# Kernel optimization log

Measured on AMD Instinct MI355X. Metric: run time of the kernel, lower is better.

## Reference

```python
import jax, jax.numpy as jnp
from jax import lax
import numpy as np

D_MODEL = 2048
BATCH = 1
SEQ = 8192
DEPTH = 4

HEAD_DIM = 128
ROPE_THETA = 10000.0
Q_CHUNK = 128
LN_EPS = 1e-5
RMS_EPS = 1e-6

MOBA_HEADS = 4
MOBA_BLOCK = 256
MOBA_TOPK = 3

MLA_HEADS = 4
MLA_Q_RANK = 512
MLA_KV_RANK = 512
MLA_NOPE = 128
MLA_ROPE = 64
MLA_V = 128

NSA_HEADS = 4
NSA_CMP_STRIDE = 16
NSA_CMP_LEN = 2 * NSA_CMP_STRIDE
NSA_SEL_BLOCK = 64
NSA_SEL_TOPK = 16
NSA_WINDOW = 512
NSA_BRANCH_KV = 6

DSA_HEADS = 4
DSA_IDX_HEADS = 16
DSA_IDX_DIM = 64
DSA_TOPK = 256

MEM_LEN = 256
MEM_HEADS = 4

D_FF = 5632
D_MIX = (MOBA_HEADS + MLA_HEADS + NSA_HEADS + DSA_HEADS) * HEAD_DIM
DN_ALPHA = (2 * DEPTH) ** 0.25
DN_BETA = (8 * DEPTH) ** -0.25

IN_SIZES = (
    MOBA_HEADS * HEAD_DIM, MOBA_HEADS * HEAD_DIM, MOBA_HEADS * HEAD_DIM,
    MLA_Q_RANK, MLA_KV_RANK, MLA_ROPE,
    NSA_HEADS * HEAD_DIM, NSA_BRANCH_KV * HEAD_DIM, 3 * NSA_HEADS,
    DSA_HEADS * HEAD_DIM, DSA_HEADS * HEAD_DIM, DSA_HEADS * HEAD_DIM,
    DSA_IDX_HEADS * DSA_IDX_DIM, DSA_IDX_DIM, DSA_IDX_HEADS,
)
D_IN = sum(IN_SIZES)


def layer_norm(x, g, b):
    xf = x.astype(jnp.float32)
    mu = jnp.mean(xf, -1, keepdims=True)
    var = jnp.mean(jnp.square(xf - mu), -1, keepdims=True)
    return ((xf - mu) * lax.rsqrt(var + LN_EPS) * g + b).astype(x.dtype)


def rms_norm(x, g):
    xf = x.astype(jnp.float32)
    return (xf * lax.rsqrt(jnp.mean(xf * xf, -1, keepdims=True) + RMS_EPS) * g).astype(x.dtype)


def rope(x, pos):
    d = x.shape[-1]
    inv = ROPE_THETA ** (-jnp.arange(0, d, 2, dtype=jnp.float32) / d)
    ang = pos.astype(jnp.float32)[..., None] * inv
    cos, sin = jnp.cos(ang)[:, :, None, :], jnp.sin(ang)[:, :, None, :]
    x1, x2 = jnp.split(x.astype(jnp.float32), 2, axis=-1)
    return jnp.concatenate([x1 * cos - x2 * sin, x1 * sin + x2 * cos], -1).astype(x.dtype)


def masked_softmax(logits, mask):
    lf = jnp.where(mask, logits.astype(jnp.float32), -jnp.inf)
    m = jnp.max(lf, -1, keepdims=True)
    m = jnp.where(jnp.isfinite(m), m, 0.0)
    e = jnp.where(mask, jnp.exp(lf - m), 0.0)
    s = jnp.sum(e, -1, keepdims=True)
    return e / jnp.where(s > 0, s, 1.0)


def to_chunks(t):
    b, s = t.shape[:2]
    return jnp.moveaxis(t.reshape((b, s // Q_CHUNK, Q_CHUNK) + t.shape[2:]), 1, 0)


def from_chunks(t):
    t = jnp.moveaxis(t, 0, 1)
    return t.reshape((t.shape[0], -1) + t.shape[3:])


def swiglu(x, w_gu, w_down):
    g, u = jnp.split(x @ w_gu, 2, axis=-1)
    return (jax.nn.silu(g) * u) @ w_down


def moba_attention(q, k, v, pos):
    B, S, H, D = q.shape
    q, k = rope(q, pos), rope(k, pos)
    nb = -(-S // MOBA_BLOCK)
    pad = ((0, 0), (0, nb * MOBA_BLOCK - S), (0, 0), (0, 0))
    kb = jnp.pad(k, pad).reshape(B, nb, MOBA_BLOCK, H, D).transpose(0, 3, 1, 2, 4)
    vb = jnp.pad(v, pad).reshape(B, nb, MOBA_BLOCK, H, D).transpose(0, 3, 1, 2, 4)
    k_mean = jnp.mean(kb.astype(jnp.float32), axis=3)
    n_sel = min(MOBA_TOPK, nb - 1)
    scale = D ** -0.5
    b_ix = jnp.arange(B)[:, None, None, None]
    h_ix = jnp.arange(H)[None, :, None, None]

    def block(args):
        qc, c = args
        qc = qc.transpose(0, 2, 1, 3)
        qpos = c * Q_CHUNK + jnp.arange(Q_CHUNK)
        cur = qpos[0] // MOBA_BLOCK
        k_own = lax.dynamic_index_in_dim(kb, cur, axis=2, keepdims=False)
        v_own = lax.dynamic_index_in_dim(vb, cur, axis=2, keepdims=False)
        own_pos = cur * MOBA_BLOCK + jnp.arange(MOBA_BLOCK)
        logits = [jnp.einsum('bhqd,bhkd->bhqk', qc, k_own)]
        masks = [jnp.broadcast_to(own_pos[None, :] <= qpos[:, None], (B, H, Q_CHUNK, MOBA_BLOCK))]
        if n_sel > 0:
            gate = jnp.einsum('bhqd,bhnd->bhqn', qc.astype(jnp.float32), k_mean)
            gate = jnp.where(jnp.arange(nb) < cur, gate, -jnp.inf)
            _, idx = lax.top_k(gate, n_sel)
            k_sel = kb[b_ix, h_ix, idx]
            v_sel = vb[b_ix, h_ix, idx]
            logits.append(jnp.einsum('bhqd,bhqnkd->bhqnk', qc, k_sel).reshape(B, H, Q_CHUNK, n_sel * MOBA_BLOCK))
            sel_ok = jnp.broadcast_to((idx < cur)[..., None], idx.shape + (MOBA_BLOCK,))
            masks.append(sel_ok.reshape(B, H, Q_CHUNK, n_sel * MOBA_BLOCK))
        p = masked_softmax(jnp.concatenate(logits, -1) * scale, jnp.concatenate(masks, -1)).astype(v.dtype)
        out = jnp.einsum('bhqk,bhkd->bqhd', p[..., :MOBA_BLOCK], v_own)
        if n_sel > 0:
            p_sel = p[..., MOBA_BLOCK:].reshape(B, H, Q_CHUNK, n_sel, MOBA_BLOCK)
            out = out + jnp.einsum('bhqnk,bhqnkd->bqhd', p_sel, v_sel)
        return out

    out = lax.map(block, (to_chunks(q), jnp.arange(S // Q_CHUNK)))
    return from_chunks(out).reshape(B, S, H * D)


def mla_attention(c_q, c_kv, k_rope, g_cq, g_ckv, w_uq, w_ukv, pos):
    B, S, _ = c_q.shape
    q = (rms_norm(c_q, g_cq) @ w_uq).reshape(B, S, MLA_HEADS, MLA_NOPE + MLA_ROPE)
    q_nope, q_rope = q[..., :MLA_NOPE], rope(q[..., MLA_NOPE:], pos)
    kv = (rms_norm(c_kv, g_ckv) @ w_ukv).reshape(B, S, MLA_HEADS, MLA_NOPE + MLA_V)
    k_nope, v = kv[..., :MLA_NOPE], kv[..., MLA_NOPE:]
    k_r = rope(k_rope[:, :, None, :], pos)[:, :, 0]
    scale = (MLA_NOPE + MLA_ROPE) ** -0.5
    kpos = jnp.arange(S)

    def block(args):
        qn, qr, c = args
        qpos = c * Q_CHUNK + jnp.arange(Q_CHUNK)
        logits = (jnp.einsum('bqhd,bkhd->bhqk', qn, k_nope) + jnp.einsum('bqhd,bkd->bhqk', qr, k_r)) * scale
        p = masked_softmax(logits, kpos[None, :] <= qpos[:, None]).astype(v.dtype)
        return jnp.einsum('bhqk,bkhd->bqhd', p, v)

    out = lax.map(block, (to_chunks(q_nope), to_chunks(q_rope), jnp.arange(S // Q_CHUNK)))
    return from_chunks(out).reshape(B, S, MLA_HEADS * MLA_V)


def nsa_attention(q, kv, gate_logits, cmp_pe, cmp_w1, cmp_w2, pos):
    B, S, H, D = q.shape
    k_cmp, v_cmp, k_slc, v_slc, k_win, v_win = (kv[:, :, i] for i in range(NSA_BRANCH_KV))
    scale = D ** -0.5
    t_pos = jnp.arange(S)

    n_cmp = S // NSA_CMP_STRIDE - 1

    def compress(t, i):
        tw = t.reshape(B, S // NSA_CMP_STRIDE, NSA_CMP_STRIDE, D)
        blocks = jnp.concatenate([tw[:, :-1], tw[:, 1:]], axis=2) + cmp_pe[i]
        return jax.nn.gelu(blocks.reshape(B, n_cmp, NSA_CMP_LEN * D) @ cmp_w1[i]) @ cmp_w2[i]

    kc, vc = compress(k_cmp, 0), compress(v_cmp, 1)
    cmp_end = jnp.arange(n_cmp) * NSA_CMP_STRIDE + NSA_CMP_LEN - 1
    p_cmp = masked_softmax(jnp.einsum('bshd,bnd->bhsn', q, kc) * scale, cmp_end[None, :] <= t_pos[:, None])
    o_cmp = jnp.einsum('bhsn,bnd->bshd', p_cmp.astype(vc.dtype), vc)

    ratio = NSA_SEL_BLOCK // NSA_CMP_STRIDE
    lead = NSA_CMP_LEN // NSA_CMP_STRIDE - 1
    n_blk = S // NSA_SEL_BLOCK
    pp = jnp.pad(jnp.sum(p_cmp, axis=1), ((0, 0), (0, 0), (lead, ratio * n_blk - n_cmp)))
    imp = sum(pp[..., r:r + ratio * n_blk:ratio] for r in range(ratio + lead))
    blk = jnp.arange(n_blk)
    cur = (t_pos // NSA_SEL_BLOCK)[:, None]
    forced = (blk == 0) | (blk == cur) | (blk == cur - 1)
    imp = jnp.where(blk > cur, -jnp.inf, jnp.where(forced, jnp.inf, imp))
    k_top = min(NSA_SEL_TOPK, n_blk)
    _, sel_idx = lax.top_k(imp, k_top)
    sel_valid = sel_idx <= cur

    q_r = rope(q, pos)
    k_slc = rope(k_slc[:, :, None], pos)[:, :, 0]
    k_win = rope(k_win[:, :, None], pos)[:, :, 0]
    ksb = k_slc.reshape(B, n_blk, NSA_SEL_BLOCK, D)
    vsb = v_slc.reshape(B, n_blk, NSA_SEL_BLOCK, D)
    kwp = jnp.pad(k_win, ((0, 0), (NSA_WINDOW, 0), (0, 0)))
    vwp = jnp.pad(v_win, ((0, 0), (NSA_WINDOW, 0), (0, 0)))
    b_ix = jnp.arange(B)[:, None, None]

    def block(args):
        qc, idx, valid, c = args
        qpos = c * Q_CHUNK + jnp.arange(Q_CHUNK)
        k_sel = ksb[b_ix, idx].reshape(B, Q_CHUNK, k_top * NSA_SEL_BLOCK, D)
        v_sel = vsb[b_ix, idx].reshape(B, Q_CHUNK, k_top * NSA_SEL_BLOCK, D)
        kpos = (idx[..., None] * NSA_SEL_BLOCK + jnp.arange(NSA_SEL_BLOCK)).reshape(B, Q_CHUNK, -1)
        m_sel = (kpos <= qpos[None, :, None]) & jnp.repeat(valid, NSA_SEL_BLOCK, axis=-1)
        p = masked_softmax(jnp.einsum('bqhd,bqkd->bhqk', qc, k_sel) * scale, m_sel[:, None])
        o_slc = jnp.einsum('bhqk,bqkd->bqhd', p.astype(v_sel.dtype), v_sel)
        start = c * Q_CHUNK
        k_w = lax.dynamic_slice_in_dim(kwp, start, NSA_WINDOW + Q_CHUNK, axis=1)
        v_w = lax.dynamic_slice_in_dim(vwp, start, NSA_WINDOW + Q_CHUNK, axis=1)
        wpos = start - NSA_WINDOW + jnp.arange(NSA_WINDOW + Q_CHUNK)
        diff = qpos[:, None] - wpos[None, :]
        m_win = (wpos[None, :] >= 0) & (diff >= 0) & (diff < NSA_WINDOW)
        p = masked_softmax(jnp.einsum('bqhd,bkd->bhqk', qc, k_w) * scale, m_win)
        o_win = jnp.einsum('bhqk,bkd->bqhd', p.astype(v_w.dtype), v_w)
        return o_slc, o_win

    o_slc, o_win = lax.map(block, (to_chunks(q_r), to_chunks(sel_idx), to_chunks(sel_valid), jnp.arange(S // Q_CHUNK)))
    o_slc, o_win = from_chunks(o_slc), from_chunks(o_win)
    g = jax.nn.sigmoid(gate_logits.astype(jnp.float32)).reshape(B, S, H, 3).astype(q.dtype)
    out = g[..., 0:1] * o_cmp + g[..., 1:2] * o_slc + g[..., 2:3] * o_win
    return out.reshape(B, S, H * D)


# ... rest of the reference not shown
```

## Files before the change

kernel.hip:

```cpp
#include <hip/hip_runtime.h>
#include <cstdio>
#include <cstdint>

#ifndef PROBE_P0
#define PROBE_P0 1
#endif
#ifndef USE_FA
#define USE_FA 1
#endif
#ifndef FA_MASK
#define FA_MASK 0x1f
#endif
#ifndef MK_STEP_LAUNCHES
#define MK_STEP_LAUNCHES 0
#endif

#define GAS __attribute__((address_space(1)))
#define LAS __attribute__((address_space(3)))
typedef _Float16 h16;
typedef _Float16 half8 __attribute__((ext_vector_type(8)));
typedef _Float16 half4 __attribute__((ext_vector_type(4)));
typedef _Float16 half2v __attribute__((ext_vector_type(2)));
typedef float f32x4 __attribute__((ext_vector_type(4)));
typedef float f32x2 __attribute__((ext_vector_type(2)));
typedef unsigned u32x4 __attribute__((ext_vector_type(4)));
typedef unsigned long long u64;

constexpr int S = 8192, DM = 2048, DFF = 5632, DEPTH = 4, MEMLEN = 256;
// ... 48 lines not shown
constexpr size_t WS_DK   = WS_DQ + 4 * HEADBUF;
constexpr size_t WS_DV   = WS_DK + 4 * HEADBUF;
constexpr size_t WS_IQ   = WS_DV + 4 * HEADBUF;
constexpr size_t WS_IK   = WS_IQ + (size_t)S * 1024 * 2;
constexpr size_t WS_SSQQ = WS_IK + (size_t)S * 64 * 2;
constexpr size_t WS_SSQKV = WS_SSQQ + (size_t)S * 8 * 4;
constexpr size_t WS_YK   = WS_SSQKV + (size_t)S * 8 * 4;
constexpr size_t WS_YV   = WS_YK + (size_t)4 * 512 * 256 * 4;
constexpr size_t WS_KC   = WS_YV + (size_t)4 * 512 * 256 * 4;
constexpr size_t WS_VC   = WS_KC + (size_t)512 * 128 * 4;
constexpr size_t WS_CBIAS = WS_VC + (size_t)512 * 128 * 4;
constexpr size_t WS_KMEAN = WS_CBIAS + (size_t)DEPTH * 2 * 128 * 4;
constexpr size_t WS_MOBASEL = WS_KMEAN + (size_t)4 * 32 * 128 * 4;
constexpr size_t WS_OCMP = WS_MOBASEL + (size_t)S * 16 * 4;
constexpr size_t WS_NSASEL = WS_OCMP + (size_t)S * 512 * 4;
constexpr size_t WS_NSAMASK = WS_NSASEL + (size_t)S * 16 * 4;
constexpr size_t WS_DSALIST = WS_NSAMASK + (size_t)S * 4 * 4;
constexpr size_t WS_DSAMASK = WS_DSALIST + (size_t)S * 256 * 4;
constexpr size_t WS_OMIX = WS_DSAMASK + (size_t)S * 128 * 8;
constexpr size_t WS_MQ   = WS_OMIX + (size_t)S * DM * 2;
constexpr size_t WS_MO   = WS_MQ + 4 * HEADBUF;
constexpr size_t WS_KC16 = WS_MO + (size_t)S * 512 * 2;
constexpr size_t WS_VC16 = WS_KC16 + (size_t)512 * 128 * 2;
constexpr size_t WS_LNG = WS_VC16 + (size_t)512 * 128 * 2;
constexpr size_t WS_LNB = WS_LNG + (size_t)16 * DM * 4;
constexpr size_t WS_W2C = WS_LNB + (size_t)16 * DM * 4;
constexpr size_t WS_SCORES = al256(WS_W2C + (size_t)8 * 128 * 128 * 4);
constexpr size_t WS_END  = WS_SCORES + (size_t)S * S * 4;

constexpr int CW_TMO = 0, CW_CODE = 1, CW_BAR = 4096;

constexpr int RING_BYTES = 131072;
constexpr int LDSCTL_OFF = RING_BYTES, MISC_OFF = LDSCTL_OFF + 320;
constexpr int LDS_BYTES = 147456;

#define RLX_AGENT __ATOMIC_RELAXED, __HIP_MEMORY_SCOPE_AGENT
#define LDS_WAIT() asm volatile("s_waitcnt lgkmcnt(0)" ::: "memory")
#define VM_WAIT() asm volatile("s_waitcnt vmcnt(0)" ::: "memory")

__device__ const double ROPE_INV[64] = {
1.0, 0.8659643233600653, 0.7498942093324559, 0.6493816315762113,
0.5623413251903491, 0.4869675251658631, 0.4216965034285822, 0.3651741272548377,
0.31622776601683794, 0.27384196342643613, 0.23713737056616552, 0.2053525026457146,
0.1778279410038923, 0.1539926526059492, 0.1333521432163324, 0.11547819846894582,
0.1, 0.08659643233600653, 0.07498942093324558, 0.06493816315762113,
0.05623413251903491, 0.04869675251658631, 0.042169650342858224, 0.03651741272548377,
0.03162277660168379, 0.027384196342643614, 0.023713737056616554, 0.02053525026457146,
// ... 557 lines not shown
    const float p = valid ? __expf(lg - mn) : 0.f;
    a.l = a.l * alpha + wave_sum(p); a.o0 *= alpha; a.o1 *= alpha; a.m = mn;
    u64 mask = __ballot(valid);
    while (mask) { const int j = __builtin_ctzll(mask); mask &= mask - 1;
        const float pj = __builtin_bit_cast(float, __builtin_amdgcn_readlane(__builtin_bit_cast(int, p), j)); const int kj = __builtin_amdgcn_readlane(key, j);
        const half2v v = *(const half2v*)(V + (size_t)kj * ldv + 2 * lane);
        a.o0 += pj * (float)v[0]; a.o1 += pj * (float)v[1]; }
}
__device__ __forceinline__ void load_q(LAS float* qs, const h16* q, int nd, int lane) {
    for (int i = lane; i < nd / 2; i += 64) { const half2v v = *(const half2v*)(q + 2 * i); qs[2 * i] = (float)v[0]; qs[2 * i + 1] = (float)v[1]; }
    LDS_WAIT(); asm volatile("" ::: "memory");
}
__device__ __forceinline__ void store_o(h16* dst, const AttnAcc& a, int lane) {
    const float inv = a.l > 0.f ? 1.0f / a.l : 0.f; half2v o; o[0] = (h16)(a.o0 * inv); o[1] = (h16)(a.o1 * inv); *(half2v*)(dst + 2 * lane) = o;
}
#define WAVE_ITEMS(it, total) for (int it = blockIdx.x * NWAVES + F.wave; it < (total); it += F.G * NWAVES)
constexpr float SC128 = 0.08838834764831845f, SC192 = 0.07216878364870323f;

__device__ __forceinline__ void moba_kmean_phase(Frame& F, int slot) { int lane = F.lane; asm volatile("" : "+v"(lane));
    const int it = slot * 8 + F.wave, h = it >> 5, n = it & 31; const h16* k = (const h16*)(F.ws + WS_AK + (size_t)h * HEADBUF) + (size_t)n * 256 * 128 + 2 * lane;
    float s0 = 0.f, s1 = 0.f;
#pragma unroll 16
    for (int r = 0; r < 256; ++r) { const half2v v = *(const half2v*)(k + (size_t)r * 128); s0 += (float)v[0]; s1 += (float)v[1]; }
    float* o = (float*)(F.ws + WS_KMEAN) + (size_t)it * 128 + 2 * lane; o[0] = s0 * (1.f / 256.f); o[1] = s1 * (1.f / 256.f);
}
__device__ __forceinline__ float gelu_tanh(float x) { const float u = 0.7978845608028654f * (x + 0.044715f * x * x * x); return 0.5f * x * (1.0f + tanhf(u)); }
__device__ __forceinline__ void nsa_cmp2_phase(Frame& F, int l) { int lane = F.lane; asm volatile("" : "+v"(lane));
    LAS float* hs = (LAS float*)(F.lds + F.wave * 16384);
    WAVE_ITEMS(it, 2 * 511) { const int br = it / 511, i = it % 511;
        const float* Y = (const float*)(F.ws + (br ? WS_YV : WS_YK)); const float* cb = (const float*)(F.ws + WS_CBIAS) + (l * 2 + br) * 128;
        const float* w2 = (const float*)(F.ws + WS_W2C) + (size_t)(l * 2 + br) * 128 * 128;
#pragma unroll
        for (int e = 0; e < 2; ++e) { const int n = lane + 64 * e; float a = cb[n];
#pragma unroll
            for (int ks = 0; ks < 4; ++ks) a += Y[(size_t)ks * 512 * 256 + (size_t)i * 256 + n] + Y[(size_t)ks * 512 * 256 + (size_t)(i + 1) * 256 + 128 + n];
            hs[n] = gelu_tanh(a); }
        LDS_WAIT(); asm volatile("" ::: "memory");
        float o0 = 0.f, o1 = 0.f;
        for (int k = 0; k < 128; ++k) { const float hv = hs[k]; o0 += hv * w2[k * 128 + lane]; o1 += hv * w2[k * 128 + 64 + lane]; }
        float* o = (float*)(F.ws + (br ? WS_VC : WS_KC)) + (size_t)i * 128; o[lane] = o0; o[64 + lane] = o1;
        h16* o16 = (h16*)(F.ws + (br ? WS_VC16 : WS_KC16)) + (size_t)i * 128; o16[lane] = (h16)o0; o16[64 + lane] = (h16)o1;
        if (i == 510) { o16[128 + lane] = (h16)0.f; o16[192 + lane] = (h16)0.f; }
        LDS_WAIT(); asm volatile("" ::: "memory"); }
}
__device__ __forceinline__ void moba_gate_phase(Frame& F) { int lane = F.lane; asm volatile("" : "+v"(lane));
    WAVE_ITEMS(it, S * 4) { const int t = it >> 2, h = it & 3, cur = t >> 8;
        int* sel = (int*)(F.ws + WS_MOBASEL) + (size_t)t * 16 + h * 4;
        const int n = lane & 31; float g = -__builtin_inff();
        if (n < cur) { const h16* q = (const h16*)(F.ws + WS_AQ + (size_t)h * HEADBUF) + (size_t)t * 128; const float* km = (const float*)(F.ws + WS_KMEAN) + (size_t)(h * 32 + n) * 128;
            float a = 0.f;
            for (int d = 0; d < 128; d += 8) { const half8 qv = *(const half8*)(q + d); const f32x4 k0 = *(const f32x4*)(km + d), k1 = *(const f32x4*)(km + d + 4);
                a += (float)qv[0] * k0[0] + (float)qv[1] * k0[1] + (float)qv[2] * k0[2] + (float)qv[3] * k0[3] + (float)qv[4] * k1[0] + (float)qv[5] * k1[1] + (float)qv[6] * k1[2] + (float)qv[7] * k1[3]; }
            g = a; }
        if (lane >= 32) g = -__builtin_inff();
#pragma unroll
        for (int r = 0; r < 3; ++r) { const float mx = wave_max(g); int idx = -1;
            if (mx > -__builtin_inff()) { const u64 bm = __ballot(g == mx); idx = __builtin_ctzll(bm); if (lane == idx) g = -__builtin_inff(); }
            if (lane == 0) sel[r] = idx; }
    }
}
__device__ __forceinline__ void dsa_score_phase(Frame& F) { int lane = F.lane; asm volatile("" : "+v"(lane));
// ... 69 lines not shown
          for (int r = 0; r < 5; ++r) im += pp[4 * b + r];
          v0 = (b > cur) ? -__builtin_inff() : ((b == 0 || b == cur || b == cur - 1) ? __builtin_inff() : im); }
        { const int b = lane + 64; float im = 0.f;
#pragma unroll
          for (int r = 0; r < 5; ++r) im += pp[4 * b + r];
          v1 = (b > cur) ? -__builtin_inff() : ((b == cur || b == cur - 1) ? __builtin_inff() : im); }
        int* sel = (int*)(F.ws + WS_NSASEL) + (size_t)t * 16; unsigned m0 = 0, m1 = 0, m2 = 0, m3 = 0;
        for (int r = 0; r < 16; ++r) { const float mx = wave_max(fmaxf(v0, v1)); int idx = -1;
            if (mx > -__builtin_inff()) { const u64 b0 = __ballot(v0 == mx), b1 = __ballot(v1 == mx);
                idx = b0 ? __builtin_ctzll(b0) : 64 + __builtin_ctzll(b1);
                if (idx < 64) { if (lane == idx) v0 = -__builtin_inff(); } else { if (lane == idx - 64) v1 = -__builtin_inff(); }
                if (idx < 32) m0 |= 1u << idx; else if (idx < 64) m1 |= 1u << (idx - 32); else if (idx < 96) m2 |= 1u << (idx - 64); else m3 |= 1u << (idx - 96); }
            if (lane == 0) sel[r] = idx; }
        if (lane == 0) { unsigned* mk = (unsigned*)(F.ws + WS_NSAMASK) + (size_t)t * 4; mk[0] = m0; mk[1] = m1; mk[2] = m2; mk[3] = m3; }
        LDS_WAIT(); asm volatile("" ::: "memory");
    }
}
__device__ __forceinline__ unsigned f2key(float f) { const unsigned u = __builtin_bit_cast(unsigned, f); return (u & 0x80000000u) ? ~u : (u | 0x80000000u); }
__device__ __forceinline__ int wave_sum_i(int v) {
#pragma unroll
    for (int o = 1; o < 64; o <<= 1) v += __shfl_xor(v, o);
    return v;
}
__device__ __forceinline__ void dsa_topk_phase(Frame& F) { int lane = F.lane; asm volatile("" : "+v"(lane));
    WAVE_ITEMS(t, S) {
        asm volatile("" : "+v"(lane));
        const float* sc = (const float*)(F.ws + WS_SCORES) + (size_t)t * S + lane;
        int* list = (int*)(F.ws + WS_DSALIST) + (size_t)t * 256; u64* bm = (u64*)(F.ws + WS_DSAMASK) + (size_t)t * 128;
        unsigned u[128];
#pragma unroll
        for (int c = 0; c < 128; ++c) { u[c] = 0u; if (c * 64 <= t) { const bool ok = lane <= t - c * 64; const float v = ok ? sc[c * 64] : 0.f; u[c] = ok ? f2key(v) : 0u; } }
        unsigned T = 0u; int need_eq = 0;
        if (t >= 256) {
            for (int b = 31; b >= 0; --b) { const unsigned cand = T | (1u << b); int cnt = 0;
#pragma unroll
                for (int c = 0; c < 128; ++c) cnt += (u[c] >= cand) ? 1 : 0;
                cnt = wave_sum_i(cnt);
                if (cnt >= 256) T = cand; }
            int gt = 0;
#pragma unroll
            for (int c = 0; c < 128; ++c) gt += (u[c] > T) ? 1 : 0;
            need_eq = 256 - wave_sum_i(gt);
        } else T = 1u;
        int base = 0;
#pragma unroll
        for (int c = 0; c < 128; ++c) {
            bool selv = u[c] > T;
            if (need_eq > 0) { const u64 eq = __ballot(u[c] == T);
                if (eq) { const int rank = __builtin_popcountll(eq & ((1ull << lane) - 1ull)); selv = selv || (u[c] == T && rank < need_eq); need_eq -= min(need_eq, (int)__builtin_popcountll(eq)); } }
            const u64 sm = __ballot(selv);
            if (lane == 0) bm[c] = sm;
            if (selv) list[base + __builtin_popcountll(sm & ((1ull << lane) - 1ull))] = c * 64 + lane;
            base += __builtin_popcountll(sm);
            __builtin_amdgcn_sched_barrier(0);
        }
        for (int i = base + lane; i < 256; i += 64) list[i] = -1;
    }
}
__device__ __forceinline__ void moba_attn_phase(Frame& F) { int lane = F.lane; asm volatile("" : "+v"(lane));
    LAS float* qs = (LAS float*)(F.lds + F.wave * 16384);
    WAVE_ITEMS(it, S * 4) { const int t = it >> 2, h = it & 3, cur = t >> 8;
        const h16* K = (const h16*)(F.ws + WS_AK + (size_t)h * HEADBUF); const h16* V = (const h16*)(F.ws + WS_AV + (size_t)h * HEADBUF);
        load_q(qs, (const h16*)(F.ws + WS_AQ + (size_t)h * HEADBUF) + (size_t)t * 128, 128, lane);
        const int* sel = (const int*)(F.ws + WS_MOBASEL) + (size_t)t * 16 + h * 4;
        AttnAcc a; attn_init(a);
        for (int bi = 0; bi < 4; ++bi) { const int blk = bi == 0 ? cur : sel[bi - 1]; if (blk < 0) continue;
            for (int c = 0; c < 4; ++c) { const int s = blk * 256 + c * 64 + lane; const int key = (s <= t) ? s : -1;
                if (blk * 256 + c * 64 > t) break;
                const float lg = dot_h(qs, K + (size_t)(key < 0 ? 0 : key) * 128, 16) * SC128;
                attn_chunk(a, key, lg, V, 128, lane); } }
        store_o((h16*)(F.ws + WS_OMIX) + (size_t)t * DM + h * 128, a, lane);
        LDS_WAIT(); asm volatile("" ::: "memory"); }
}
__device__ __forceinline__ void mla_attn_phase(Frame& F) { int lane = F.lane; asm volatile("" : "+v"(lane));
    LAS float* qs = (LAS float*)(F.lds + F.wave * 16384);
    WAVE_ITEMS(it, S * 4) { const int t = it >> 2, h = it & 3;
        const h16* K = (const h16*)(F.ws + WS_KN + (size_t)h * HEADBUF); const h16* KR = (const h16*)(F.ws + WS_BKR); const h16* V = (const h16*)(F.ws + WS_BV + (size_t)h * HEADBUF);
        load_q(qs, (const h16*)(F.ws + WS_Q192) + ((size_t)h * S + t) * 192, 192, lane);
        AttnAcc a; attn_init(a);
// ... 290 lines not shown
                    for (int rr = 0; rr < 16; ++rr) c[rr] = 0.f;
#pragma unroll
                    for (int d0 = 0; d0 < 4; ++d0) c = __builtin_amdgcn_mfma_f32_32x32x16_f16(a[tl][d0], b[d0], c, 0, 0, 0);
                    float s0 = 0.f, s1 = 0.f;
#pragma unroll
                    for (int rr = 0; rr < 8; ++rr) { s0 += wv[tl][rr] * fmaxf(c[rr], 0.f); s1 += wv[tl][8 + rr] * fmaxf(c[8 + rr], 0.f); }
                    auto sw = __builtin_amdgcn_permlane32_swap(__float_as_uint(s0), __float_as_uint(s1), false, false);
                    const float tot = __uint_as_float(sw[0]) + __uint_as_float(sw[1]);
                    ((float*)(ws + WS_SCORES))[(size_t)(t0 + 2 * tl + hi) * S + ks + sub + r32] = tot;
                }
            }
        }
    }
    __syncthreads();
}
}

namespace nsx {
__device__ __forceinline__ void mask16(fa::f32x16& p, int dq) {
    const float NEG = -__builtin_inff();
#pragma unroll
    for (int r = 0; r < 16; ++r) { const int c = (r & 3) + 8 * (r >> 2); if (dq - c < 0) p[r] = NEG; }
}
__device__ __forceinline__ void imp_select_unit(unsigned char* ws, LAS float* impL  , int unit, int lane_in) {
    int lane = lane_in; asm volatile("" : "+v"(lane));
    const int r32 = lane & 31, hi = lane >> 5, t0 = unit * 32, row = t0 + r32;
    const int nvis = row >= 31 ? ((row - 31) >> 4) + 1 : 0;
    const int nvmax = (t0 >> 4) + 1;
    const int NHT = (nvmax + 31) >> 5;
    const float C2 = 1.4426950408889634f * SC128;
    const h16* kc = (const h16*)(ws + WS_KC16);
    float m[4], l[4];
#pragma unroll
    for (int h = 0; h < 4; ++h) { m[h] = -1e30f; l[h] = 0.f; }
    fa::f32x16 p; half8 kf[8], qf[8];
#define NSX_LOADK(ht) do { const h16* kp_ = kc + (size_t)((ht) * 32 + r32) * 128 + hi * 8; _Pragma("unroll") for (int d0 = 0; d0 < 8; ++d0) kf[d0] = *(const half8*)(kp_ + d0 * 16); } while (0)
#define NSX_QK(h) do { const h16* qp_ = (const h16*)(ws + WS_CQRAW + (size_t)(h) * HEADBUF) + (size_t)row * 128 + hi * 8; _Pragma("unroll") for (int d0 = 0; d0 < 8; ++d0) qf[d0] = *(const half8*)(qp_ + d0 * 16); \
        _Pragma("unroll") for (int r = 0; r < 16; ++r) p[r] = 0.f; \
        _Pragma("unroll") for (int d0 = 0; d0 < 8; ++d0) p = __builtin_amdgcn_mfma_f32_32x32x16_f16(kf[d0], qf[d0], p, 0, 0, 0); } while (0)
    for (int ht = 0; ht < NHT; ++ht) {
        NSX_LOADK(ht);
#pragma unroll
        for (int h = 0; h < 4; ++h) {
            NSX_QK(h);
            mask16(p, nvis - 1 - ht * 32 - 4 * hi);
            float pmax = p[0];
#pragma unroll
            for (int r = 1; r < 16; ++r) pmax = fmaxf(pmax, p[r]);
            { auto rr = __builtin_amdgcn_permlane32_swap(__float_as_uint(pmax), __float_as_uint(pmax), false, false); pmax = fmaxf(__uint_as_float(rr[0]), __uint_as_float(rr[1])); }
            const float mn = fmaxf(m[h], pmax), al = __builtin_amdgcn_exp2f((m[h] - mn) * C2), mnL = -mn * C2;
            float ps = 0.f;
#pragma unroll
            for (int r = 0; r < 16; ++r) ps += __builtin_amdgcn_exp2f(fmaf(p[r], C2, mnL));
            { auto rr = __builtin_amdgcn_permlane32_swap(__float_as_uint(ps), __float_as_uint(ps), false, false); ps = __uint_as_float(rr[0]) + __uint_as_float(rr[1]); }
            l[h] = l[h] * al + ps; m[h] = mn;
        }
    }
    float mL[4], il[4];
#pragma unroll
    for (int h = 0; h < 4; ++h) { mL[h] = -m[h] * C2; il[h] = l[h] > 0.f ? 1.0f / l[h] : 0.f; }
#pragma unroll
    for (int i = 0; i < 64; ++i) impL[i * 64 + lane] = 0.f;
    float carry = 0.f;
    for (int ht = 0; ht < NHT; ++ht) {
        {
            NSX_LOADK(ht);
            float G[4], L[4];
#pragma unroll
            for (int g = 0; g < 4; ++g) { G[g] = 0.f; L[g] = 0.f; }
#pragma unroll
            for (int h = 0; h < 4; ++h) {
                NSX_QK(h);
                mask16(p, nvis - 1 - ht * 32 - 4 * hi);
#pragma unroll
                for (int g = 0; g < 4; ++g) {
                    const float a0 = __builtin_amdgcn_exp2f(fmaf(p[4 * g], C2, mL[h])), a1 = __builtin_amdgcn_exp2f(fmaf(p[4 * g + 1], C2, mL[h])), a2 = __builtin_amdgcn_exp2f(fmaf(p[4 * g + 2], C2, mL[h])), a3 = __builtin_amdgcn_exp2f(fmaf(p[4 * g + 3], C2, mL[h]));
                    G[g] += ((a0 + a1) + (a2 + a3)) * il[h]; L[g] += a3 * il[h];
                }
            }
#pragma unroll
            for (int g = 0; g < 4; ++g) {
                const float A = g == 0 ? carry : L[g - 1], B = L[g];
                auto rr = __builtin_amdgcn_permlane32_swap(__float_as_uint(A), __float_as_uint(B), false, false);
                const float prev = hi ? __uint_as_float(rr[0]) : __uint_as_float(rr[1]);
                impL[(4 * ht + g) * 64 + lane] = G[g] + prev;
            }
            carry = L[3];
        }
    }
#undef NSX_LOADK
#undef NSX_QK
    LDS_WAIT(); asm volatile("" ::: "memory");
    const int cur = row >> 6;
    unsigned key[64];
#pragma unroll
    for (int i = 0; i < 64; ++i) { const int b = 8 * (i >> 2) + 2 * (i & 3) + hi;
        const unsigned vb = (__float_as_uint(impL[i * 64 + lane]) & 0xFFFFFF80u) | (unsigned)(127 - b);
        const bool forced = (b == 0) || (b == cur) || (b == cur - 1);
        key[i] = b > cur ? 0u : (forced ? (0x7F800000u | (unsigned)(127 - b)) : vb); }
    unsigned prev = 0xFFFFFFFFu, m0 = 0u, m1 = 0u, m2 = 0u, m3 = 0u;
    for (int rnd = 0; rnd < 16; ++rnd) {
        unsigned best = 0u;
#pragma unroll
        for (int i = 0; i < 64; ++i) { const unsigned c = key[i] < prev ? key[i] : 0u; best = best > c ? best : c; }
        { auto rr = __builtin_amdgcn_permlane32_swap(best, best, false, false); best = rr[0] > rr[1] ? rr[0] : rr[1]; }
        if (best != 0u) { const unsigned b = 127u - (best & 127u), bit = 1u << (b & 31u);
            m0 |= (b < 32u) ? bit : 0u; m1 |= (b >= 32u && b < 64u) ? bit : 0u; m2 |= (b >= 64u && b < 96u) ? bit : 0u; m3 |= (b >= 96u) ? bit : 0u; }
        prev = best;
    }
    if (hi == 0) { u32x4 mk = {m0, m1, m2, m3}; *(u32x4*)((unsigned*)(ws + WS_NSAMASK) + (size_t)row * 4) = mk; }
}
}

constexpr int CW_QUEUE = 8192;
__device__ __forceinline__ int fa_ticket(Frame& F, unsigned* head) {
    LAS int* tk = (LAS int*)(F.lds + fa::OFF_TICKET);
    if (F.tid == 0) *tk = (int)__hip_atomic_fetch_add(head, 1u, __ATOMIC_RELAXED, __HIP_MEMORY_SCOPE_AGENT);
    __syncthreads();
    const int u = *tk;
    __syncthreads();
    return u;
}
__device__ __forceinline__ void fa_mixer_phase(Frame& F, int l) {
    LAS char* lds = (LAS char*)F.lds; unsigned char* ws = F.ws;
    for (;;) {
        const int u = fa_ticket(F, F.ctl + CW_QUEUE + 64 * l);
        if (u >= 512) break;
        const int qb = 31 - (u >> 4), type = (u >> 2) & 3, h = u & 3, P0 = qb * 256;
        if (!((FA_MASK >> type) & 1)) continue;
        fa::UnitArgs U; U.P0 = P0; U.j_lo = 0; U.j_hi = (P0 + 255) / 64 + 1; U.KR = nullptr; U.mk = nullptr; U.gate = nullptr; U.gidx = 0; U.ocmp = nullptr; U.epi = 0; U.old = DM;
        if (type == 0) {
            U.Q = (const h16*)(ws + WS_Q192) + ((size_t)h * S + P0) * 192; U.qld = 192; U.K = (const h16*)(ws + WS_KN + (size_t)h * HEADBUF); U.KR = (const h16*)(ws + WS_BKR); U.V = (const h16*)(ws + WS_BV + (size_t)h * HEADBUF);
            U.O = (h16*)(ws + WS_OMIX) + (size_t)P0 * DM + 512 + h * 128;
            fa::run_unit<fa::K_MLA>(lds, U, F.tid);
// ... 5 lines not shown
            fa::run_unit<fa::K_WIN>(lds, U, F.tid);
        } else if (type == 2) {
            U.Q = (const h16*)(ws + WS_AQ + (size_t)h * HEADBUF) + (size_t)P0 * 128; U.qld = 128; U.K = (const h16*)(ws + WS_AK + (size_t)h * HEADBUF); U.V = (const h16*)(ws + WS_AV + (size_t)h * HEADBUF);
            U.O = (h16*)(ws + WS_OMIX) + (size_t)P0 * DM + h * 128; U.mk = (const int*)(ws + WS_MOBASEL) + h * 4;
            fa::run_unit<fa::K_MOBA>(lds, U, F.tid);
        } else {
            U.Q = (const h16*)(ws + WS_DQ + (size_t)h * HEADBUF) + (size_t)P0 * 128; U.qld = 128; U.K = (const h16*)(ws + WS_DK + (size_t)h * HEADBUF); U.V = (const h16*)(ws + WS_DV + (size_t)h * HEADBUF);
            U.O = (h16*)(ws + WS_OMIX) + (size_t)P0 * DM + 1536 + h * 128; U.mk = ws + WS_DSAMASK;
            fa::run_unit<fa::K_DSA>(lds, U, F.tid);
        }
    }
}
__device__ __forceinline__ void fa_cmp_phase(Frame& F) {
    LAS char* lds = (LAS char*)F.lds; unsigned char* ws = F.ws;
    for (int u = blockIdx.x; u < 128; u += F.G) {
        const int qb = 31 - (u >> 2), h = u & 3, P0 = qb * 256;
        fa::UnitArgs U; U.P0 = P0; U.j_lo = 0; U.j_hi = ((((P0 + 224) >> 4) + 1) + 63) >> 6; U.KR = nullptr; U.mk = nullptr; U.ocmp = nullptr; U.old = DM;
        U.Q = (const h16*)(ws + WS_CQRAW + (size_t)h * HEADBUF) + (size_t)P0 * 128; U.qld = 128; U.K = (const h16*)(ws + WS_KC16); U.V = (const h16*)(ws + WS_VC16);
        U.O = (h16*)(ws + WS_OMIX) + (size_t)P0 * DM + 1024 + h * 128; U.gate = (const float*)(ws + WS_SMALL); U.gidx = h * 3; U.epi = 3;
        fa::run_unit<fa::K_CMP>(lds, U, F.tid);
    }
}
__device__ __forceinline__ void nsa_imp_phase(Frame& F) {
    if (F.wave == 0) for (int u = blockIdx.x; u < 256; u += F.G) nsx::imp_select_unit(F.ws, (LAS float*)F.lds, u, F.lane);
}
__device__ __forceinline__ void fa_mem_phase(Frame& F, int l) {
    LAS char* lds = (LAS char*)F.lds; unsigned char* ws = F.ws;
    for (int u = blockIdx.x; u < 128; u += F.G) {
        const int qb = u >> 2, h = u & 3, P0 = qb * 256;
        fa::UnitArgs U; U.P0 = P0; U.j_lo = 0; U.j_hi = 4; U.KR = nullptr; U.mk = nullptr; U.gate = nullptr; U.gidx = 0; U.ocmp = nullptr; U.epi = 0;
        U.Q = (const h16*)(ws + WS_MQ + (size_t)h * HEADBUF) + (size_t)P0 * 128; U.qld = 128;
        U.K = (const h16*)(ws + WS_MK) + (size_t)((l * 4 + h) * MEMLEN) * 128; U.V = (const h16*)(ws + WS_MV) + (size_t)((l * 4 + h) * MEMLEN) * 128;
        U.O = (h16*)(ws + WS_MO) + (size_t)P0 * 512 + h * 128; U.old = 512;
        fa::run_unit<fa::K_MEM>(lds, U, F.tid);
    }
}

enum { PHB_P0, PHB_KMEAN, PHB_CMP2, PHB_GATE, PHB_SCORE, PHB_CMPSEL, PHB_TOPK, PHB_MOBA, PHB_MLA, PHB_NSA, PHB_DSA, PHB_MEMA, PHB_LN, PHB_GMKV, PHB_GSWIGLU, PHB_GWIN, PHB_GUQ, PHB_GUKV, PHB_GY, PHB_GMQ, PHB_GRESID };
#ifndef SKIPMASK
#define SKIPMASK 0u
#endif
constexpr int SLOTS = 7, NSTEPS = 2 + 16 * SLOTS;
struct Args { const float* in[19]; float* out; unsigned char* ws; int lo, hi; };
__global__ void __launch_bounds__(NTHREADS, 2) mk_fwd(Args args) {
    extern __shared__ __attribute__((aligned(16))) unsigned char lds_raw[];
    Frame F;
    F.lds = (LAS unsigned char*)lds_raw;
// ... 33 lines not shown
                PH(GSWIGLU, (pg8::gemm_phase<EpiSwiglu, pg8::StaticOrder, true, true>(F.lds, g, So, E)));
                END(base);
            }
        } else if (kind == 1) {
            resA = (const h16*)(ws + WS_OMIX); resB = (const h16*)(ws + WS_WOUT) + (size_t)l * DM * DM; resK = DM; resS = 1.0f; lnidx = 1;
            if (IN(base)) {
                pg8::Gemm g{xh, (const h16*)(ws + WS_WIN) + (size_t)l * NIN * DM, S, NIN, DM}; pg8::StaticOrder So; So.init(S, NIN, F.G, (int)blockIdx.x);
                EpiProj<JOB_WIN> E{ws, 0};
                PH(GWIN, (pg8::gemm_phase<EpiProj<JOB_WIN>, pg8::StaticOrder, true, true>(F.lds, g, So, E)));
                END(base);
            }
            if (IN(base + 1)) {
                const int nb = (int)blockIdx.x, Gn = F.G;
                for (int it = nb; it < 256; it += Gn) {
                    if (it < 96) { pg8::Gemm g{(const h16*)(ws + WS_BCQ), (const h16*)(ws + WS_WUQ) + (size_t)l * 768 * 512, S, 768, 512}; pg8::OneUnit So{it / 3, it % 3, true};
                        EpiProj<JOB_UQ> E{ws, 0}; pg8::gemm_phase<EpiProj<JOB_UQ>, pg8::OneUnit, true, true>(F.lds, g, So, E); }
                    else if (it < 224) { const int i2 = it - 96; pg8::Gemm g{(const h16*)(ws + WS_BCKV), (const h16*)(ws + WS_WUKV) + (size_t)l * 1024 * 512, S, 1024, 512}; pg8::OneUnit So{i2 >> 2, i2 & 3, true};
                        EpiProj<JOB_UKV> E{ws, 0}; pg8::gemm_phase<EpiProj<JOB_UKV>, pg8::OneUnit, true, true>(F.lds, g, So, E); }
                    else if (it < 240) { const int i3 = it - 224, br = i3 & 1, pm = (i3 >> 1) & 1, ks = i3 >> 2;
                        pg8::Gemm g{(const h16*)(ws + (br ? WS_VCMP : WS_KCMP)) + ks * 512, (const h16*)(ws + WS_WC1) + (size_t)(l * 2 + br) * 256 * 2048 + ks * 512, 512, 256, 512, 2048, 2048}; pg8::OneUnit So{pm, 0, true};
                        EpiProj<JOB_Y> E{ws, br + 2 * ks}; pg8::gemm_phase<EpiProj<JOB_Y>, pg8::OneUnit, true, true>(F.lds, g, So, E); }
                    else PH(KMEAN, moba_kmean_phase(F, it - 240));
                }
                END(base + 1);
            }
            if (IN(base + 2)) { PH(CMP2, nsa_cmp2_phase(F, l)); PH(GATE, moba_gate_phase(F)); dsx::score_phase(F); END(base + 2); }
            if (IN(base + 3)) {
#if USE_FA
                fa_cmp_phase(F); nsa_imp_phase(F);
#else
                PH(CMPSEL, nsa_cmp_select_phase(F));
#endif
                PH(TOPK, dsa_topk_phase(F)); END(base + 3); }
            if (IN(base + 4)) {
#if USE_FA
                fa_mixer_phase(F, l);
                if (!(FA_MASK & 1)) mla_attn_phase(F);
                if (!(FA_MASK & 2)) nsa_attn_phase(F);
                if (!(FA_MASK & 4)) moba_attn_phase(F);
                if (!(FA_MASK & 8)) dsa_attn_phase(F);
#else
                PH(MOBA, moba_attn_phase(F)); PH(MLA, mla_attn_phase(F)); PH(NSA, nsa_attn_phase(F)); PH(DSA, dsa_attn_phase(F));
#endif
                END(base + 4); }
        } else {
            resA = (const h16*)(ws + WS_MO); resB = (const h16*)(ws + WS_WMO) + (size_t)l * DM * 512; resK = 512; resS = 1.0f; lnidx = 2;
            if (IN(base)) {
                pg8::Gemm g{xh, (const h16*)(ws + WS_WMQ) + (size_t)l * 512 * DM, S, 512, DM}; pg8::StaticOrder So; So.init(S, 512, F.G, (int)blockIdx.x);
                EpiProj<JOB_MQ> E{ws, 0};
                PH(GMQ, (pg8::gemm_phase<EpiProj<JOB_MQ>, pg8::StaticOrder, true, true>(F.lds, g, So, E)));
                END(base);
            }
            if (IN(base + 1)) {
#if USE_FA
                if (FA_MASK & 16) fa_mem_phase(F, l); else mem_attn_phase(F, l);
#else
// ... 50 lines not shown
```

Baseline: 11.70 ms.

## Use MFMA for MoBA gate, split NSA importance, size top-k per query range

The MoBA gate scoring moves from a scalar per-token dot product to 32x32 MFMA tiles. The block-mean keys are stored as high and low fp16 halves so the MFMA result stays close to the fp32 value. NSA importance selection now splits each unit's key tiles between a pair of waves and merges their softmax statistics and carries through LDS, instead of running on one wave per block. DSA top-k is templated on the number of visible chunks and stops the radix search early on an exact count, avoiding full 128-chunk register arrays for early queries. The DSA score phase also moves into the previous step, and probe repeat loops are added that default to a single pass.

```diff
diff --git a/kernel.hip b/kernel.hip
--- a/kernel.hip
+++ b/kernel.hip
@@ -4,6 +4,10 @@
 
 #ifndef PROBE_P0
 #define PROBE_P0 1
+#endif
+#ifndef PROBE_TOPK_N
+#define PROBE_TOPK_N 1
+#define PROBE_IMP_N 1
 #endif
 #ifndef USE_FA
 #define USE_FA 1
@@ -98,7 +102,9 @@
 constexpr size_t WS_MO   = WS_MQ + 4 * HEADBUF;
 constexpr size_t WS_KC16 = WS_MO + (size_t)S * 512 * 2;
 constexpr size_t WS_VC16 = WS_KC16 + (size_t)512 * 128 * 2;
-constexpr size_t WS_LNG = WS_VC16 + (size_t)512 * 128 * 2;
+constexpr size_t WS_KMH = WS_VC16 + (size_t)512 * 128 * 2;
+constexpr size_t WS_KML = WS_KMH + (size_t)4 * 32 * 128 * 2;
+constexpr size_t WS_LNG = WS_KML + (size_t)4 * 32 * 128 * 2;
 constexpr size_t WS_LNB = WS_LNG + (size_t)16 * DM * 4;
 constexpr size_t WS_W2C = WS_LNB + (size_t)16 * DM * 4;
 constexpr size_t WS_SCORES = al256(WS_W2C + (size_t)8 * 128 * 128 * 4);
@@ -702,7 +708,10 @@
     float s0 = 0.f, s1 = 0.f;
 #pragma unroll 16
     for (int r = 0; r < 256; ++r) { const half2v v = *(const half2v*)(k + (size_t)r * 128); s0 += (float)v[0]; s1 += (float)v[1]; }
-    float* o = (float*)(F.ws + WS_KMEAN) + (size_t)it * 128 + 2 * lane; o[0] = s0 * (1.f / 256.f); o[1] = s1 * (1.f / 256.f);
+    const float m0 = s0 * (1.f / 256.f), m1 = s1 * (1.f / 256.f);
+    float* o = (float*)(F.ws + WS_KMEAN) + (size_t)it * 128 + 2 * lane; o[0] = m0; o[1] = m1;
+    half2v hh, hl; hh[0] = (h16)m0; hh[1] = (h16)m1; hl[0] = (h16)(m0 - (float)hh[0]); hl[1] = (h16)(m1 - (float)hh[1]);
+    *(half2v*)((h16*)(F.ws + WS_KMH) + (size_t)it * 128 + 2 * lane) = hh; *(half2v*)((h16*)(F.ws + WS_KML) + (size_t)it * 128 + 2 * lane) = hl;
 }
 __device__ __forceinline__ float gelu_tanh(float x) { const float u = 0.7978845608028654f * (x + 0.044715f * x * x * x); return 0.5f * x * (1.0f + tanhf(u)); }
 __device__ __forceinline__ void nsa_cmp2_phase(Frame& F, int l) { int lane = F.lane; asm volatile("" : "+v"(lane));
@@ -717,6 +726,7 @@
             hs[n] = gelu_tanh(a); }
         LDS_WAIT(); asm volatile("" ::: "memory");
         float o0 = 0.f, o1 = 0.f;
+#pragma unroll 16
         for (int k = 0; k < 128; ++k) { const float hv = hs[k]; o0 += hv * w2[k * 128 + lane]; o1 += hv * w2[k * 128 + 64 + lane]; }
         float* o = (float*)(F.ws + (br ? WS_VC : WS_KC)) + (size_t)i * 128; o[lane] = o0; o[64 + lane] = o1;
         h16* o16 = (h16*)(F.ws + (br ? WS_VC16 : WS_KC16)) + (size_t)i * 128; o16[lane] = (h16)o0; o16[64 + lane] = (h16)o1;
@@ -832,39 +842,49 @@
     for (int o = 1; o < 64; o <<= 1) v += __shfl_xor(v, o);
     return v;
 }
-__device__ __forceinline__ void dsa_topk_phase(Frame& F) { int lane = F.lane; asm volatile("" : "+v"(lane));
+template <int NCH>
+__device__ __forceinline__ void dsa_topk_query(unsigned char* ws, int t, int lane_in) {
+    int lane = lane_in; asm volatile("" : "+v"(lane));
+    const float* sc = (const float*)(ws + WS_SCORES) + (size_t)t * S + lane;
+    int* list = (int*)(ws + WS_DSALIST) + (size_t)t * 256; u64* bm = (u64*)(ws + WS_DSAMASK) + (size_t)t * 128;
+    unsigned u[NCH];
+#pragma unroll
+    for (int c = 0; c < NCH; ++c) { const bool ok = lane <= t - c * 64; const float v = ok ? sc[c * 64] : 0.f; u[c] = ok ? f2key(v) : 0u; }
+    unsigned T = 1u; int need_eq = 0; bool ge = false;
+    if (t >= 256) {
+        T = 0u;
+        for (int b = 31; b >= 0; --b) { const unsigned cand = T | (1u << b); int cnt = 0;
+#pragma unroll
+            for (int c = 0; c < NCH; ++c) asm volatile("v_cmp_ge_u32 vcc, %1, %2\n\tv_addc_co_u32 %0, vcc, 0, %0, vcc" : "+v"(cnt) : "v"(u[c]), "v"(cand) : "vcc");
+            cnt = wave_sum_i(cnt);
+            if (cnt >= 256) T = cand;
+            if (cnt == 256) { ge = true; break; } }
+        if (!ge) { int gt = 0;
+#pragma unroll
+            for (int c = 0; c < NCH; ++c) asm volatile("v_cmp_gt_u32 vcc, %1, %2\n\tv_addc_co_u32 %0, vcc, 0, %0, vcc" : "+v"(gt) : "v"(u[c]), "v"(T) : "vcc");
+            need_eq = 256 - wave_sum_i(gt); }
+    }
+    int base = 0;
+#pragma unroll
+    for (int c = 0; c < NCH; ++c) {
+        bool selv = ge ? (u[c] >= T) : (u[c] > T);
+        if (need_eq > 0) { const u64 eq = __ballot(u[c] == T);
+            if (eq) { const int rank = __builtin_popcountll(eq & ((1ull << lane) - 1ull)); selv = selv || (u[c] == T && rank < need_eq); need_eq -= min(need_eq, (int)__builtin_popcountll(eq)); } }
+        const u64 sm = __ballot(selv);
+        if (lane == 0) bm[c] = sm;
+        if (selv) list[base + __builtin_popcountll(sm & ((1ull << lane) - 1ull))] = c * 64 + lane;
+        base += __builtin_popcountll(sm);
+        __builtin_amdgcn_sched_barrier(0);
+    }
+    for (int i = NCH + lane; i < 128; i += 64) bm[i] = 0ull;
+    for (int i = base + lane; i < 256; i += 64) list[i] = -1;
+}
+__device__ __forceinline__ void dsa_topk_phase(Frame& F) {
     WAVE_ITEMS(t, S) {
-        asm volatile("" : "+v"(lane));
-        const float* sc = (const float*)(F.ws + WS_SCORES) + (size_t)t * S + lane;
-        int* list = (int*)(F.ws + WS_DSALIST) + (size_t)t * 256; u64* bm = (u64*)(F.ws + WS_DSAMASK) + (size_t)t * 128;
-        unsigned u[128];
-#pragma unroll
-        for (int c = 0; c < 128; ++c) { u[c] = 0u; if (c * 64 <= t) { const bool ok = lane <= t - c * 64; const float v = ok ? sc[c * 64] : 0.f; u[c] = ok ? f2key(v) : 0u; } }
-        unsigned T = 0u; int need_eq = 0;
-        if (t >= 256) {
-            for (int b = 31; b >= 0; --b) { const unsigned cand = T | (1u << b); int cnt = 0;
-#pragma unroll
-                for (int c = 0; c < 128; ++c) cnt += (u[c] >= cand) ? 1 : 0;
-                cnt = wave_sum_i(cnt);
-                if (cnt >= 256) T = cand; }
-            int gt = 0;
-#pragma unroll
-            for (int c = 0; c < 128; ++c) gt += (u[c] > T) ? 1 : 0;
-            need_eq = 256 - wave_sum_i(gt);
-        } else T = 1u;
-        int base = 0;
-#pragma unroll
-        for (int c = 0; c < 128; ++c) {
-            bool selv = u[c] > T;
-            if (need_eq > 0) { const u64 eq = __ballot(u[c] == T);
-                if (eq) { const int rank = __builtin_popcountll(eq & ((1ull << lane) - 1ull)); selv = selv || (u[c] == T && rank < need_eq); need_eq -= min(need_eq, (int)__builtin_popcountll(eq)); } }
-            const u64 sm = __ballot(selv);
-            if (lane == 0) bm[c] = sm;
-            if (selv) list[base + __builtin_popcountll(sm & ((1ull << lane) - 1ull))] = c * 64 + lane;
-            base += __builtin_popcountll(sm);
-            __builtin_amdgcn_sched_barrier(0);
-        }
-        for (int i = base + lane; i < 256; i += 64) list[i] = -1;
+        if (t < 2048) dsa_topk_query<32>(F.ws, t, F.lane);
+        else if (t < 4096) dsa_topk_query<64>(F.ws, t, F.lane);
+        else if (t < 6144) dsa_topk_query<96>(F.ws, t, F.lane);
+        else dsa_topk_query<128>(F.ws, t, F.lane);
     }
 }
 __device__ __forceinline__ void moba_attn_phase(Frame& F) { int lane = F.lane; asm volatile("" : "+v"(lane));
@@ -1201,23 +1221,31 @@
 #pragma unroll
     for (int r = 0; r < 16; ++r) { const int c = (r & 3) + 8 * (r >> 2); if (dq - c < 0) p[r] = NEG; }
 }
-__device__ __forceinline__ void imp_select_unit(unsigned char* ws, LAS float* impL  , int unit, int lane_in) {
+__device__ __forceinline__ void imp_select_pair(unsigned char* ws, LAS float* uL, int unit, int sub  , int lane_in) {
     int lane = lane_in; asm volatile("" : "+v"(lane));
-    const int r32 = lane & 31, hi = lane >> 5, t0 = unit * 32, row = t0 + r32;
+    const bool live = unit >= 0;
+    const int r32 = lane & 31, hi = lane >> 5, t0 = (live ? unit : 0) * 32, row = t0 + r32;
     const int nvis = row >= 31 ? ((row - 31) >> 4) + 1 : 0;
-    const int nvmax = (t0 >> 4) + 1;
-    const int NHT = (nvmax + 31) >> 5;
+    const int NHT = (((t0 >> 4) + 1) + 31) >> 5, hA = (NHT + 1) >> 1;
+    const int h_lo = sub ? hA : 0, h_hi = live ? (sub ? NHT : hA) : 0;
     const float C2 = 1.4426950408889634f * SC128;
     const h16* kc = (const h16*)(ws + WS_KC16);
+    LAS float* impL = uL; LAS float* stL = uL + 64 * 64; LAS float* carL = stL + 2 * 8 * 64;
+    half8 qf[4][8];
+    if (live) {
+#pragma unroll
+        for (int h = 0; h < 4; ++h) { const h16* qp = (const h16*)(ws + WS_CQRAW + (size_t)h * HEADBUF) + (size_t)row * 128 + hi * 8;
+#pragma unroll
+            for (int d0 = 0; d0 < 8; ++d0) qf[h][d0] = *(const half8*)(qp + d0 * 16); }
+    }
     float m[4], l[4];
 #pragma unroll
     for (int h = 0; h < 4; ++h) { m[h] = -1e30f; l[h] = 0.f; }
-    fa::f32x16 p; half8 kf[8], qf[8];
+    fa::f32x16 p; half8 kf[8];
 #define NSX_LOADK(ht) do { const h16* kp_ = kc + (size_t)((ht) * 32 + r32) * 128 + hi * 8; _Pragma("unroll") for (int d0 = 0; d0 < 8; ++d0) kf[d0] = *(const half8*)(kp_ + d0 * 16); } while (0)
-#define NSX_QK(h) do { const h16* qp_ = (const h16*)(ws + WS_CQRAW + (size_t)(h) * HEADBUF) + (size_t)row * 128 + hi * 8; _Pragma("unroll") for (int d0 = 0; d0 < 8; ++d0) qf[d0] = *(const half8*)(qp_ + d0 * 16); \
-        _Pragma("unroll") for (int r = 0; r < 16; ++r) p[r] = 0.f; \
-        _Pragma("unroll") for (int d0 = 0; d0 < 8; ++d0) p = __builtin_amdgcn_mfma_f32_32x32x16_f16(kf[d0], qf[d0], p, 0, 0, 0); } while (0)
-    for (int ht = 0; ht < NHT; ++ht) {
+#define NSX_QK(h) do { _Pragma("unroll") for (int r = 0; r < 16; ++r) p[r] = 0.f; \
+        _Pragma("unroll") for (int d0 = 0; d0 < 8; ++d0) p = __builtin_amdgcn_mfma_f32_32x32x16_f16(kf[d0], qf[h][d0], p, 0, 0, 0); } while (0)
+    for (int ht = h_lo; ht < h_hi; ++ht) {
         NSX_LOADK(ht);
 #pragma unroll
         for (int h = 0; h < 4; ++h) {
@@ -1235,46 +1263,56 @@
             l[h] = l[h] * al + ps; m[h] = mn;
         }
     }
+    if (live) {
+#pragma unroll
+        for (int h = 0; h < 4; ++h) { stL[(sub * 8 + h) * 64 + lane] = m[h]; stL[(sub * 8 + 4 + h) * 64 + lane] = l[h]; }
+#pragma unroll
+        for (int i = 0; i < 32; ++i) impL[(32 * sub + i) * 64 + lane] = 0.f;
+        if (sub == 0) carL[lane] = 0.f;
+    }
+    __syncthreads();
     float mL[4], il[4];
 #pragma unroll
-    for (int h = 0; h < 4; ++h) { mL[h] = -m[h] * C2; il[h] = l[h] > 0.f ? 1.0f / l[h] : 0.f; }
-#pragma unroll
-    for (int i = 0; i < 64; ++i) impL[i * 64 + lane] = 0.f;
+    for (int h = 0; h < 4; ++h) { const float ma = stL[h * 64 + lane], la = stL[(4 + h) * 64 + lane], mb = stL[(8 + h) * 64 + lane], lb = stL[(12 + h) * 64 + lane];
+        const float mm = fmaxf(ma, mb), ll = la * __builtin_amdgcn_exp2f((ma - mm) * C2) + lb * __builtin_amdgcn_exp2f((mb - mm) * C2);
+        mL[h] = -mm * C2; il[h] = ll > 0.f ? 1.0f / ll : 0.f; }
     float carry = 0.f;
-    for (int ht = 0; ht < NHT; ++ht) {
-        {
-            NSX_LOADK(ht);
-            float G[4], L[4];
-#pragma unroll
-            for (int g = 0; g < 4; ++g) { G[g] = 0.f; L[g] = 0.f; }
-#pragma unroll
-            for (int h = 0; h < 4; ++h) {
-                NSX_QK(h);
-                mask16(p, nvis - 1 - ht * 32 - 4 * hi);
-#pragma unroll
-                for (int g = 0; g < 4; ++g) {
-                    const float a0 = __builtin_amdgcn_exp2f(fmaf(p[4 * g], C2, mL[h])), a1 = __builtin_amdgcn_exp2f(fmaf(p[4 * g + 1], C2, mL[h])), a2 = __builtin_amdgcn_exp2f(fmaf(p[4 * g + 2], C2, mL[h])), a3 = __builtin_amdgcn_exp2f(fmaf(p[4 * g + 3], C2, mL[h]));
-                    G[g] += ((a0 + a1) + (a2 + a3)) * il[h]; L[g] += a3 * il[h];
-                }
+    for (int ht = h_lo; ht < h_hi; ++ht) {
+        NSX_LOADK(ht);
+        float G[4], L[4];
+#pragma unroll
+        for (int g = 0; g < 4; ++g) { G[g] = 0.f; L[g] = 0.f; }
+#pragma unroll
+        for (int h = 0; h < 4; ++h) {
+            NSX_QK(h);
+            mask16(p, nvis - 1 - ht * 32 - 4 * hi);
+#pragma unroll
+            for (int g = 0; g < 4; ++g) {
+                const float a0 = __builtin_amdgcn_exp2f(fmaf(p[4 * g], C2, mL[h])), a1 = __builtin_amdgcn_exp2f(fmaf(p[4 * g + 1], C2, mL[h])), a2 = __builtin_amdgcn_exp2f(fmaf(p[4 * g + 2], C2, mL[h])), a3 = __builtin_amdgcn_exp2f(fmaf(p[4 * g + 3], C2, mL[h]));
+                G[g] += ((a0 + a1) + (a2 + a3)) * il[h]; L[g] += a3 * il[h];
             }
-#pragma unroll
-            for (int g = 0; g < 4; ++g) {
-                const float A = g == 0 ? carry : L[g - 1], B = L[g];
-                auto rr = __builtin_amdgcn_permlane32_swap(__float_as_uint(A), __float_as_uint(B), false, false);
-                const float prev = hi ? __uint_as_float(rr[0]) : __uint_as_float(rr[1]);
-                impL[(4 * ht + g) * 64 + lane] = G[g] + prev;
-            }
-            carry = L[3];
         }
+#pragma unroll
+        for (int g = 0; g < 4; ++g) {
+            const float A = g == 0 ? carry : L[g - 1], B = L[g];
+            auto rr = __builtin_amdgcn_permlane32_swap(__float_as_uint(A), __float_as_uint(B), false, false);
+            const float prev = hi ? __uint_as_float(rr[0]) : __uint_as_float(rr[1]);
+            impL[(4 * ht + g) * 64 + lane] = G[g] + prev;
+        }
+        carry = L[3];
     }
 #undef NSX_LOADK
 #undef NSX_QK
-    LDS_WAIT(); asm volatile("" ::: "memory");
+    if (live && sub == 0) carL[lane] = carry;
+    __syncthreads();
+    if (!live || sub != 0) return;
     const int cur = row >> 6;
+    const float cA = (hi == 0 && hA < NHT) ? carL[lane + 32] : 0.f;
     unsigned key[64];
 #pragma unroll
     for (int i = 0; i < 64; ++i) { const int b = 8 * (i >> 2) + 2 * (i & 3) + hi;
-        const unsigned vb = (__float_as_uint(impL[i * 64 + lane]) & 0xFFFFFF80u) | (unsigned)(127 - b);
+        float iv = impL[i * 64 + lane]; if (i == 4 * hA) iv += cA;
+        const unsigned vb = (__float_as_uint(iv) & 0xFFFFFF80u) | (unsigned)(127 - b);
         const bool forced = (b == 0) || (b == cur) || (b == cur - 1);
         key[i] = b > cur ? 0u : (forced ? (0x7F800000u | (unsigned)(127 - b)) : vb); }
     unsigned prev = 0xFFFFFFFFu, m0 = 0u, m1 = 0u, m2 = 0u, m3 = 0u;
@@ -1289,6 +1327,34 @@
     }
     if (hi == 0) { u32x4 mk = {m0, m1, m2, m3}; *(u32x4*)((unsigned*)(ws + WS_NSAMASK) + (size_t)row * 4) = mk; }
 }
+}
+
+__device__ __forceinline__ void moba_gate_mfma_phase(Frame& F) { int lane = F.lane; asm volatile("" : "+v"(lane));
+    const int r32 = lane & 31, hi = lane >> 5; unsigned char* ws = F.ws;
+    WAVE_ITEMS(it, 4 * 256) { const int h = it >> 8, t0 = (it & 255) * 32, row = t0 + r32, cur = t0 >> 8;
+        int* sel = (int*)(ws + WS_MOBASEL) + (size_t)row * 16 + h * 4;
+        if (cur == 0) { if (hi == 0) { sel[0] = -1; sel[1] = -1; sel[2] = -1; } continue; }
+        const h16* qp = (const h16*)(ws + WS_AQ + (size_t)h * HEADBUF) + (size_t)row * 128 + hi * 8;
+        const h16* kh = (const h16*)(ws + WS_KMH) + (size_t)(h * 32 + r32) * 128 + hi * 8; const h16* kl = (const h16*)(ws + WS_KML) + (size_t)(h * 32 + r32) * 128 + hi * 8;
+        fa::f32x16 c;
+#pragma unroll
+        for (int r = 0; r < 16; ++r) c[r] = 0.f;
+#pragma unroll
+        for (int d0 = 0; d0 < 8; ++d0) { const half8 q = *(const half8*)(qp + d0 * 16);
+            c = __builtin_amdgcn_mfma_f32_32x32x16_f16(*(const half8*)(kh + d0 * 16), q, c, 0, 0, 0);
+            c = __builtin_amdgcn_mfma_f32_32x32x16_f16(*(const half8*)(kl + d0 * 16), q, c, 0, 0, 0); }
+        unsigned key[16];
+#pragma unroll
+        for (int r = 0; r < 16; ++r) { const int n = fa::crow(r, hi); const float v = c[r]; key[r] = n < cur ? ((f2key(v) & ~31u) | (unsigned)(31 - n)) : 0u; }
+        unsigned prev = 0xFFFFFFFFu;
+#pragma unroll
+        for (int rnd = 0; rnd < 3; ++rnd) { unsigned best = 0u;
+#pragma unroll
+            for (int r = 0; r < 16; ++r) { const unsigned x = key[r] < prev ? key[r] : 0u; best = best > x ? best : x; }
+            { auto rr = __builtin_amdgcn_permlane32_swap(best, best, false, false); best = rr[0] > rr[1] ? rr[0] : rr[1]; }
+            if (hi == 0) sel[rnd] = best ? 31 - (int)(best & 31u) : -1;
+            prev = best; }
+    }
 }
 
 constexpr int CW_QUEUE = 8192;
@@ -1340,7 +1406,14 @@
     }
 }
 __device__ __forceinline__ void nsa_imp_phase(Frame& F) {
-    if (F.wave == 0) for (int u = blockIdx.x; u < 256; u += F.G) nsx::imp_select_unit(F.ws, (LAS float*)F.lds, u, F.lane);
+    const int G = F.G, first = G >= 192 ? 128 : 0, nb = G >= 192 ? 64 : G;
+    const int bi = (int)blockIdx.x - first;
+    if (bi < 0 || bi >= nb) return;
+    for (int u0 = bi * 4; u0 < 256; u0 += nb * 4) {
+        const int pair = F.wave >> 1, unit = u0 + pair;
+        nsx::imp_select_pair(F.ws, (LAS float*)F.lds + pair * 5376, unit < 256 ? unit : -1, F.wave & 1, F.lane);
+        __syncthreads();
+    }
 }
 __device__ __forceinline__ void fa_mem_phase(Frame& F, int l) {
     LAS char* lds = (LAS char*)F.lds; unsigned char* ws = F.ws;
@@ -1420,16 +1493,20 @@
                         EpiProj<JOB_Y> E{ws, br + 2 * ks}; pg8::gemm_phase<EpiProj<JOB_Y>, pg8::OneUnit, true, true>(F.lds, g, So, E); }
                     else PH(KMEAN, moba_kmean_phase(F, it - 240));
                 }
+                __syncthreads();
+                dsx::score_phase(F);
                 END(base + 1);
             }
-            if (IN(base + 2)) { PH(CMP2, nsa_cmp2_phase(F, l)); PH(GATE, moba_gate_phase(F)); dsx::score_phase(F); END(base + 2); }
+            if (IN(base + 2)) { PH(CMP2, nsa_cmp2_phase(F, l)); moba_gate_mfma_phase(F); END(base + 2); }
             if (IN(base + 3)) {
 #if USE_FA
                 fa_cmp_phase(F); nsa_imp_phase(F);
 #else
                 PH(CMPSEL, nsa_cmp_select_phase(F));
 #endif
-                PH(TOPK, dsa_topk_phase(F)); END(base + 3); }
+                for (int rp_ = 0; rp_ < PROBE_TOPK_N; ++rp_) PH(TOPK, dsa_topk_phase(F));
+                for (int rp_ = 1; rp_ < PROBE_IMP_N; ++rp_) { fa_cmp_phase(F); nsa_imp_phase(F); }
+                END(base + 3); }
             if (IN(base + 4)) {
 #if USE_FA
                 fa_mixer_phase(F, l);
```

After: 10.86 ms. -7.1%, faster.
